# Kernel optimization log

Measured on AMD Instinct MI355X. Metric: run time of the kernel, lower is better.

The kernel has to match this reference:

```python
import math
import jax, jax.numpy as jnp
from jax import lax

D_MODEL = 1024
BATCH = 4
SEQ = 4096
DEPTH = 1
DEC_BATCH = 32
DEC_SEQ = 1
PAST_LEN = 16384

SSM_WIDTH = D_MODEL
SSM_GROUP = 16
SSM_GROUPS = SSM_WIDTH // SSM_GROUP
SSM_STATE = 64
SSM_CHUNK = 128
DT_MIN = 0.001
DT_MAX = 0.1
HEAD_DIM = 64
HEADS_PER_GROUP = 4
DIL_WINDOWS = (128, 512, 2048)
DIL_RATES = (1, 4, 16)
N_DIL_GROUPS = 3
ATTN_HEADS = N_DIL_GROUPS * HEADS_PER_GROUP
ATTN_WIDTH = ATTN_HEADS * HEAD_DIM
SLOT_WIDTH = HEADS_PER_GROUP * HEAD_DIM
Q_BLOCK = 128
ALIBI_MAX_EXP = 8.0
D_FF = 2816
RMS_EPS = 1e-6
IN_WIDTH = SSM_WIDTH + 3 * ATTN_WIDTH + 2 * D_MODEL


F32 = jnp.float32


def _rmsnorm(x, w):
    x32 = x.astype(F32)
    y = x32 * lax.rsqrt(jnp.mean(x32 * x32, axis=-1, keepdims=True) + RMS_EPS)
    return (y * w.astype(F32)).astype(x.dtype)


def _swiglu(h, w_gate, w_up, w_down):
    return (jax.nn.silu(h @ w_gate) * (h @ w_up)) @ w_down


def _cmul(ar, ai, br, bi):
    return ar * br - ai * bi, ar * bi + ai * br


def _scan_op(e1, e2):
    a1r, a1i, b1r, b1i = e1
    a2r, a2i, b2r, b2i = e2
    ar, ai = _cmul(a2r, a2i, a1r, a1i)
    br, bi = _cmul(a2r, a2i, b1r, b1i)
    return ar, ai, br + b2r, bi + b2i


def _s5_discretise(lambda_re, lambda_im, b_re, b_im, log_dt):
    lr = jnp.minimum(lambda_re.astype(F32), -1e-4)
    li = lambda_im.astype(F32)
    dt = jnp.exp(log_dt.astype(F32))[:, None]
    mag = jnp.exp(lr * dt)
    abar_re = mag * jnp.cos(li * dt)
    abar_im = mag * jnp.sin(li * dt)
    nr = abar_re - 1.0
    ni = abar_im
    den = lr * lr + li * li
    fr = (nr * lr + ni * li) / den
    fi = (ni * lr - nr * li) / den
    bbar_re, bbar_im = _cmul(fr[..., None], fi[..., None], b_re.astype(F32), b_im.astype(F32))
    return abar_re, abar_im, bbar_re, bbar_im


def _s5_scan(u, h0_re, h0_im, abar_re, abar_im, bbar_re, bbar_im, c_re, c_im):
    bt, length = u.shape[:2]
    chunk = SSM_CHUNK if length % SSM_CHUNK == 0 else length
    n_chunks = length // chunk
    uc = u.reshape(bt, n_chunks, chunk, SSM_GROUPS, SSM_GROUP).swapaxes(0, 1)
    a_shape = (bt, chunk, SSM_GROUPS, SSM_STATE)
    ar = jnp.broadcast_to(abar_re, a_shape)
    ai = jnp.broadcast_to(abar_im, a_shape)
    c_re32 = c_re.astype(F32)
    c_im32 = c_im.astype(F32)

    def step(carry, u_blk):
        hr, hi = carry
        br = jnp.einsum('btgc,gpc->btgp', u_blk, bbar_re)
        bi = jnp.einsum('btgc,gpc->btgp', u_blk, bbar_im)
        pr, pi, sr, si = lax.associative_scan(_scan_op, (ar, ai, br, bi), axis=1)
        xr = pr * hr[:, None] - pi * hi[:, None] + sr
        xi = pr * hi[:, None] + pi * hr[:, None] + si
        y = jnp.einsum('btgp,gkp->btgk', xr, c_re32) - jnp.einsum('btgp,gkp->btgk', xi, c_im32)
        return (xr[:, -1], xi[:, -1]), y

    (hr, hi), ys = lax.scan(step, (h0_re, h0_im), uc)
    return ys.swapaxes(0, 1).reshape(bt, length, SSM_WIDTH), hr, hi


def _dilated_attention(q, kv, q_pos, window, dilation, slopes):
    dist = jnp.arange(window // dilation + 1, dtype=jnp.int32) * dilation
    penalty = slopes[:, None] * dist.astype(F32)[None, :]

    def attend(q_blk, pos_blk):
        idx = pos_blk[:, None] - dist[None, :]
        valid = idx >= 0
        kv_g = jnp.take(kv, jnp.maximum(idx, 0), axis=1)
        s = jnp.einsum('bqhd,bqkhd->bhqk', q_blk, kv_g[:, :, :, 0], preferred_element_type=F32)
        s = s - penalty[None, :, None, :]
        s = jnp.where(valid[None, None], s, -jnp.inf)
        m = jnp.max(s, axis=-1, keepdims=True)
        p = jnp.exp(s - m)
        den = jnp.sum(p, axis=-1, keepdims=True)
        o = jnp.einsum('bhqk,bqkhd->bqhd', (p / den).astype(kv.dtype), kv_g[:, :, :, 1])
        lse = (m + jnp.log(den))[..., 0].transpose(0, 2, 1)
        return o, lse

    bt, lq = q.shape[:2]
    if lq % Q_BLOCK == 0 and lq > Q_BLOCK:
        nb = lq // Q_BLOCK
        qb = q.reshape(bt, nb, Q_BLOCK, HEADS_PER_GROUP, HEAD_DIM).swapaxes(0, 1)
        pb = q_pos.reshape(nb, Q_BLOCK)
        o, lse = lax.map(lambda a: attend(a[0], a[1]), (qb, pb))
        o = o.swapaxes(0, 1).reshape(bt, lq, HEADS_PER_GROUP, HEAD_DIM)
        lse = lse.swapaxes(0, 1).reshape(bt, lq, HEADS_PER_GROUP)
        return o, lse
    return attend(q, q_pos)


def _layer(x, h0_re, h0_im, kv_past, keep_rows, p, slopes):
    bt, length = x.shape[:2]
    x = x + 0.5 * _swiglu(_rmsnorm(x, p['ffn1_norm']), p['ffn1_w_gate'], p['ffn1_w_up'], p['ffn1_w_down'])
    h = _rmsnorm(x, p['mix_norm'])
    z = h @ p['w_in']
    cuts = [SSM_WIDTH, SSM_WIDTH + ATTN_WIDTH, SSM_WIDTH + 2 * ATTN_WIDTH,
            SSM_WIDTH + 3 * ATTN_WIDTH, SSM_WIDTH + 3 * ATTN_WIDTH + D_MODEL]
    u_a, q, k, v, g_a, g_b = jnp.split(z, cuts, axis=-1)

    abar_re, abar_im, bbar_re, bbar_im = _s5_discretise(
        p['ssm_lambda_re'], p['ssm_lambda_im'], p['ssm_b_re'], p['ssm_b_im'], p['ssm_log_dt'])
    u32 = u_a.astype(F32)
    y_ssm, hr, hi = _s5_scan(u32, h0_re.astype(F32), h0_im.astype(F32),
                             abar_re, abar_im, bbar_re, bbar_im, p['ssm_c_re'], p['ssm_c_im'])
    y_ssm = jax.nn.gelu(y_ssm + p['ssm_d'].astype(F32) * u32).astype(x.dtype)
    y_a = y_ssm * jax.nn.sigmoid(y_ssm @ p['w_glu'])

    hs = (bt, length, N_DIL_GROUPS, HEADS_PER_GROUP, HEAD_DIM)
    q = _rmsnorm(q.reshape(hs), p['q_gain']) * (HEAD_DIM ** -0.5)
    k = _rmsnorm(k.reshape(hs), p['k_gain'])
    kv_new = jnp.stack([k, v.reshape(hs)], axis=3)
    outs, lses, new_kv = [], [], []
    for g in range(N_DIL_GROUPS):
        kv_g = kv_new[:, :, g]
        if kv_past is None:
            kv_all = kv_g
            offset = 0
        else:
            kv_all = jnp.concatenate([kv_past[g].astype(kv_g.dtype), kv_g], axis=1)
            offset = kv_past[g].shape[1]
        pos = offset + jnp.arange(length, dtype=jnp.int32)
        o, lse = _dilated_attention(q[:, :, g], kv_all, pos, DIL_WINDOWS[g], DIL_RATES[g], slopes[g])
        outs.append(o)
        lses.append(lse)
        new_kv.append(kv_all[:, kv_all.shape[1] - keep_rows[g]:])
    mix_w = jax.nn.softmax(jnp.stack(lses, axis=0), axis=0)
    o_b = jnp.sum(mix_w[..., None] * jnp.stack(outs, axis=0).astype(F32), axis=0)
    o_b = o_b.astype(x.dtype).reshape(bt, length, SLOT_WIDTH)

    merged = jax.nn.sigmoid(g_a) * (y_a @ p['w_proj_a']) + jax.nn.sigmoid(g_b) * (o_b @ p['w_proj_b'])
    x = x + merged @ p['w_out']
    x = x + 0.5 * _swiglu(_rmsnorm(x, p['ffn2_norm']), p['ffn2_w_gate'], p['ffn2_w_up'], p['ffn2_w_down'])
    return x, hr.astype(h0_re.dtype), hi.astype(h0_im.dtype), new_kv


def setup_inputs(seed: int = 0) -> dict:
    key = jax.random.key(seed)
    ks = iter(jax.random.split(key, 40))
    nrm = lambda shape, s: jax.random.normal(next(ks), shape, F32) * s
    L = DEPTH
    inp = {}
    inp['x_prompt'] = nrm((BATCH, SEQ, D_MODEL), 1.0)
    inp['x_sample'] = nrm((DEC_BATCH, DEC_SEQ, D_MODEL), 1.0)
    inp['state_ssm_re'] = nrm((L, DEC_BATCH, SSM_GROUPS, SSM_STATE), 0.5)
    inp['state_ssm_im'] = nrm((L, DEC_BATCH, SSM_GROUPS, SSM_STATE), 0.5)
    for w in DIL_WINDOWS:
        inp['cache_kv_w%d' % w] = nrm((L, DEC_BATCH, min(w, PAST_LEN), 2, HEADS_PER_GROUP, HEAD_DIM), 1.0)
    inp['ffn1_norm'] = 1.0 + nrm((L, D_MODEL), 0.02)
    inp['ffn1_w_gate'] = nrm((L, D_MODEL, D_FF), D_MODEL ** -0.5)
    inp['ffn1_w_up'] = nrm((L, D_MODEL, D_FF), D_MODEL ** -0.5)
    inp['ffn1_w_down'] = nrm((L, D_FF, D_MODEL), D_FF ** -0.5)
    inp['mix_norm'] = 1.0 + nrm((L, D_MODEL), 0.02)
    inp['w_in'] = nrm((L, D_MODEL, IN_WIDTH), D_MODEL ** -0.5)
    inp['ssm_lambda_re'] = -0.5 + nrm((L, SSM_GROUPS, SSM_STATE), 0.01)
    inp['ssm_lambda_im'] = jnp.pi * jnp.arange(SSM_STATE, dtype=F32) + nrm((L, SSM_GROUPS, SSM_STATE), 0.01)
    inp['ssm_b_re'] = nrm((L, SSM_GROUPS, SSM_STATE, SSM_GROUP), (2 * SSM_GROUP) ** -0.5)
    inp['ssm_b_im'] = nrm((L, SSM_GROUPS, SSM_STATE, SSM_GROUP), (2 * SSM_GROUP) ** -0.5)
    inp['ssm_c_re'] = nrm((L, SSM_GROUPS, SSM_GROUP, SSM_STATE), SSM_STATE ** -0.5)
    inp['ssm_c_im'] = nrm((L, SSM_GROUPS, SSM_GROUP, SSM_STATE), SSM_STATE ** -0.5)
    inp['ssm_d'] = nrm((L, SSM_WIDTH), 1.0)
    inp['ssm_log_dt'] = jax.random.uniform(next(ks), (L, SSM_GROUPS), F32,
                                           minval=math.log(DT_MIN), maxval=math.log(DT_MAX))
    inp['w_glu'] = nrm((L, SSM_WIDTH, SSM_WIDTH), SSM_WIDTH ** -0.5)
    inp['q_gain'] = 1.0 + nrm((L, HEAD_DIM), 0.02)
    inp['k_gain'] = 1.0 + nrm((L, HEAD_DIM), 0.02)
    inp['w_proj_a'] = nrm((L, SSM_WIDTH, D_MODEL), SSM_WIDTH ** -0.5)
    inp['w_proj_b'] = nrm((L, SLOT_WIDTH, D_MODEL), SLOT_WIDTH ** -0.5)
    inp['w_out'] = nrm((L, D_MODEL, D_MODEL), D_MODEL ** -0.5)
    inp['ffn2_norm'] = 1.0 + nrm((L, D_MODEL), 0.02)
    inp['ffn2_w_gate'] = nrm((L, D_MODEL, D_FF), D_MODEL ** -0.5)
# ... rest of the reference not shown
```

## Files before the change

### kernel.hip

```cpp
#include <hip/hip_runtime.h>
#include <cstdio>
#include <cstdint>

#define LAS __attribute__((address_space(3)))
#define GAS __attribute__((address_space(1)))
typedef unsigned short bf16;
typedef short bf16x8 __attribute__((ext_vector_type(8)));
typedef short s16x4 __attribute__((ext_vector_type(4)));
typedef float f32x2 __attribute__((ext_vector_type(2)));
typedef float f32x4 __attribute__((ext_vector_type(4)));
typedef float f32x16 __attribute__((ext_vector_type(16)));
typedef unsigned u32x2 __attribute__((ext_vector_type(2)));
typedef unsigned u32x4 __attribute__((ext_vector_type(4)));

constexpr int DM = 1024, NBATCH = 4, SEQ = 4096, MPR = NBATCH * SEQ, NSMP = 32, MP = MPR + 256, FF = 2816, NIN = 5376;
constexpr int NG = 64, GC = 16, NPS = 64, CH = 32, NCH = SEQ / CH;
constexpr int HD = 64, AW = 768, SW = 256;
constexpr float RMS_EPS = 1e-6f;
constexpr int NWAVES = 8;

constexpr size_t O_YP = 0, O_YS = O_YP + (size_t)MPR * DM, O_PSR = O_YS + (size_t)NSMP * DM, O_PSI = O_PSR + 4 * 64 * 64,
                 O_PKV0 = O_PSI + 4 * 64 * 64, O_PKV1 = O_PKV0 + (size_t)4 * 128 * 512, O_PKV2 = O_PKV1 + (size_t)4 * 512 * 512,
                 O_SSR = O_PKV2 + (size_t)4 * 2048 * 512, O_SSI = O_SSR + 32 * 64 * 64, O_SKV0 = O_SSI + 32 * 64 * 64,
                 O_SKV1 = O_SKV0 + (size_t)32 * 128 * 512, O_SKV2 = O_SKV1 + (size_t)32 * 512 * 512, O_END = O_SKV2 + (size_t)32 * 2048 * 512;
// ... 111 lines not shown
            const unsigned og = xb_add(&bar[XB_TOP], 1u);
            const unsigned tg = og / nx;
            if (og + 1u == (tg + 1u) * nx) xb_add(&bar[XB_TOPGEN], 1u);
            else XB_SPIN(xb_ld(&bar[XB_TOPGEN]) == tg, bar);
            __builtin_amdgcn_fence(__ATOMIC_ACQUIRE, "agent");
            xb_add(&bar[XB_XGEN(b.x)], 1u);
            asm volatile("s_waitcnt vmcnt(0)" ::: "memory");
        } else {
            XB_SPIN(xb_ld(&bar[XB_XGEN(b.x)]) == gen, bar);
            __builtin_amdgcn_fence(__ATOMIC_ACQUIRE, "agent");
            asm volatile("s_waitcnt vmcnt(0)" ::: "memory");
        }
    }
    __syncthreads();
}

namespace ge {
constexpr int BM = 256, BK = 64, HALF = 128, HTB = HALF * BK * 2;
__host__ __device__ __forceinline__ int lds_byte(int r, int c) { const int st = (r >> 4) * 2 + (c >> 5), rr = r & 15, cc = c & 31, ob = rr * 64 + cc * 2; return st * 1024 + (ob ^ (((ob >> 9) & 1) << 5)); }
__host__ __device__ __forceinline__ void stage_rc(int b, int& R, int& C) { const int st = b / 1024, sb = b % 1024, swz = sb ^ (((sb >> 9) & 1) << 5); R = (st >> 1) * 16 + swz / 64; C = (st & 1) * 32 + (swz % 64) / 2; }
__host__ __device__ __forceinline__ int perm32(int rho) { const int n = rho >> 4, i = rho & 15; return 8 * (i >> 2) + 4 * n + (i & 3); }

struct Seg { const char* A; const char* B; int nt, flags, geo, pm, pn, aux, bjmask; };
struct GeoDesc { int lda, ldb, toep; };

template <class Epi, class Sched, int NGEO>
__device__ __forceinline__ void gemm_phase(LAS unsigned char* lds, const Sched& S, const Epi& E, const GeoDesc (&gd)[NGEO]) {
    const int tid = threadIdx.x, wid = __builtin_amdgcn_readfirstlane(tid >> 6), lane = tid & 63, wr = wid >> 2, wc = wid & 3, fr = lane & 15, fq = lane >> 4;
    unsigned vA[NGEO][2], vB[NGEO][2]; int kstB[NGEO], hsA[NGEO], hsB[NGEO];
#pragma unroll
    for (int g = 0; g < NGEO; ++g) {
#pragma unroll
        for (int i = 0; i < 2; ++i) { int R, C; stage_rc(tid * 16 + i * 8192, R, C); const int Rb = (R & ~31) + perm32(R & 31);
            vA[g][i] = (unsigned)(R * gd[g].lda + C * 2);
            vB[g][i] = gd[g].toep ? (unsigned)((((Rb >> 4) - (C >> 4) + 15) * 256 + (Rb & 15) * 16 + (C & 15)) * 2) : (unsigned)(Rb * gd[g].ldb + C * 2); }
        kstB[g] = gd[g].toep ? -2048 : 128; hsA[g] = HALF * gd[g].lda; hsB[g] = gd[g].toep ? 4096 : HALF * gd[g].ldb;
    }
    const unsigned ldsw = (unsigned)wid * 1024u;
    const int aoff = lds_byte(wr * 64 + fr, fq * 8), boff = lds_byte(wc * 32 + fr, fq * 8);
#define GE_SA(b, h) (((b) * 2 + (h)) * HTB)
#define GE_SB(b, h) ((4 + (b) * 2 + (h)) * HTB)
#define GE_VA(g, i) (NGEO == 1 ? vA[0][i] : ((g) ? vA[NGEO - 1][i] : vA[0][i]))
#define GE_VB(g, i) (NGEO == 1 ? vB[0][i] : ((g) ? vB[NGEO - 1][i] : vB[0][i]))
#define GE_KSB(g) (NGEO == 1 ? kstB[0] : ((g) ? kstB[NGEO - 1] : kstB[0]))
#define GE_HSA(g) (NGEO == 1 ? hsA[0] : ((g) ? hsA[NGEO - 1] : hsA[0]))
#define GE_HSB(g) (NGEO == 1 ? hsB[0] : ((g) ? hsB[NGEO - 1] : hsB[0]))
#define GE_STAGE(bufoff, gbase, v0, v1) do { \
        __builtin_amdgcn_global_load_lds((const unsigned*)((const char*)(gbase) + (v0)), (LAS unsigned*)(lds + (bufoff) + ldsw), 16, 0, 0); \
        __builtin_amdgcn_global_load_lds((const unsigned*)((const char*)(gbase) + (v1)), (LAS unsigned*)(lds + (bufoff) + ldsw + 8192), 16, 0, 0); } while (0)
#define GE_STAGE_A(bufoff, gbase, g) GE_STAGE(bufoff, gbase, GE_VA(g, 0), GE_VA(g, 1))
#define GE_STAGE_B(bufoff, gbase, g) GE_STAGE(bufoff, gbase, GE_VB(g, 0), GE_VB(g, 1))
#define GE_LDA(dst, b, h) do { _Pragma("unroll") for (int m = 0; m < 4; ++m) _Pragma("unroll") for (int k = 0; k < 2; ++k) dst[m][k] = *(const LAS bf16x8*)(lds + GE_SA(b, h) + aoff + m * 2048 + k * 1024); } while (0)
#define GE_LDB(dst, b, h) do { _Pragma("unroll") for (int n = 0; n < 2; ++n) _Pragma("unroll") for (int k = 0; k < 2; ++k) dst[n][k] = *(const LAS bf16x8*)(lds + GE_SB(b, h) + boff + n * 2048 + k * 1024); } while (0)
#define GE_MMA(ai, bj, At, Bt) do { __builtin_amdgcn_s_setprio(1); _Pragma("unroll") for (int m = 0; m < 4; ++m) _Pragma("unroll") for (int n = 0; n < 2; ++n) _Pragma("unroll") for (int k = 0; k < 2; ++k) \
        acc[ai][bj][m][n] = __builtin_amdgcn_mfma_f32_16x16x32_bf16(Bt[n][k], At[m][k], acc[ai][bj][m][n], 0, 0, 0); __builtin_amdgcn_s_setprio(0); } while (0)
#define GE_WAIT_V(n) asm volatile("s_waitcnt vmcnt(" #n ")" ::: "memory")
#define GE_WAIT_L(n) asm volatile("s_waitcnt lgkmcnt(" #n ")" ::: "memory")
#define GE_BAR __builtin_amdgcn_s_barrier()
#define GE_SCHED __builtin_amdgcn_sched_barrier(0)
// ... 20 lines not shown
    for (;;) {
        const bool has_next = S.seg(si + 1, nxt);
        const char* nA = has_next ? nxt.A : cA; const char* nB = has_next ? nxt.B : cB; const int ng = has_next ? nxt.geo : cg;
        const int nt = cur.nt;
        for (int t = 0; t < nt; t += 2) {
            const bool last = (t == nt - 2);
            const int g2 = last ? ng : cg;
            const char* a1 = cA + (size_t)(t + 1) * 128;
            const char* a2 = last ? nA : cA + (size_t)(t + 2) * 128;
            const char* b2 = last ? nB : cB + (long)(t + 2) * GE_KSB(cg);
            const char* a3 = a2 + 128; const char* b3 = b2 + GE_KSB(g2);
            GE_LDB(B0, 0, 0); GE_LDB(B1, 0, 1); GE_SCHED; GE_LDA(At, 0, 0); GE_STAGE_A(GE_SA(1, 1), a1 + GE_HSA(cg), cg);
            GE_WAIT_V(8); GE_WAIT_L(0); GE_BAR; GE_MMA(0, 0, At, B0); GE_MMA(0, 1, At, B1); GE_BAR; GE_SCHED;
            GE_LDA(At, 0, 1); GE_STAGE_B(GE_SB(0, 0), b2, g2); GE_STAGE_B(GE_SB(0, 1), b2 + GE_HSB(g2), g2); GE_STAGE_A(GE_SA(0, 0), a2, g2);
            GE_WAIT_V(8); GE_WAIT_L(0); GE_BAR; GE_MMA(1, 0, At, B0); GE_MMA(1, 1, At, B1); GE_BAR; GE_SCHED;
            GE_LDB(B0, 1, 0); GE_LDB(B1, 1, 1); GE_SCHED; GE_LDA(At, 1, 0); GE_STAGE_A(GE_SA(0, 1), a2 + GE_HSA(g2), g2);
            GE_WAIT_V(8); GE_WAIT_L(0); GE_BAR; GE_MMA(0, 0, At, B0); GE_MMA(0, 1, At, B1); GE_BAR; GE_SCHED;
            GE_LDA(At, 1, 1); GE_STAGE_B(GE_SB(1, 0), b3, g2); GE_STAGE_B(GE_SB(1, 1), b3 + GE_HSB(g2), g2); GE_STAGE_A(GE_SA(1, 0), a3, g2);
            GE_WAIT_V(8); GE_WAIT_L(0); GE_BAR; GE_MMA(1, 0, At, B0); GE_MMA(1, 1, At, B1); GE_BAR; GE_SCHED;
        }
        const bool epi = (cur.flags & 1) != 0;
        if (epi) {
            if (wr == 0) GE_BAR;
            E.template run<2, 4>(acc, cur, wr, wc, fr, fq);
        }
        if (!has_next) break;
        if (epi) {
#pragma unroll
            for (int a = 0; a < 2; ++a)
#pragma unroll
                for (int b = 0; b < 2; ++b)
#pragma unroll
                    for (int m = 0; m < 4; ++m)
#pragma unroll
                        for (int n = 0; n < 2; ++n) acc[a][b][m][n] = (f32x4){0.f, 0.f, 0.f, 0.f};
        }
        cur = nxt; cA = nA; cB = nB; cg = ng; ++si;
        if (epi) { if (wr == 1) GE_BAR; }
    }
    GE_WAIT_V(0);
    GE_BAR;
#undef GE_SA
#undef GE_SB
#undef GE_VA
#undef GE_VB
#undef GE_KSB
#undef GE_HSA
#undef GE_HSB
#undef GE_STAGE
#undef GE_STAGE_A
#undef GE_STAGE_B
#undef GE_LDA
#undef GE_LDB
#undef GE_MMA
#undef GE_WAIT_V
#undef GE_WAIT_L
#undef GE_BAR
#undef GE_SCHED
}

struct StdSched {
    const char* A; const char* B; size_t atile, btile; int nM, nN, nt, nwg, G, c;
    __device__ void init(const void* A_, int lda, const void* B_, int ldb, int M, int N, int K, int G_, int c_) {
        A = (const char*)A_; B = (const char*)B_; atile = (size_t)BM * lda; btile = (size_t)BM * ldb; nM = M / BM; nN = N / BM; nt = K / BK; nwg = nM * nN; G = G_; c = c_; }
// ... 335 lines not shown
                        *(GAS u32x4*)(V + (size_t)row * AW + grp * 256 + wc * 64 + d0) = pack8(v[bj][0], v[bj][1]);
                        if (vd) { *(GAS f32x4*)(vd + wc * 64 + d0) = v[bj][0]; *(GAS f32x4*)(vd + wc * 64 + d0 + 4) = v[bj][1]; } }
                } else {
                    bf16* G = pn < 17 ? GA : GB; const int cb = 256 * (pn < 17 ? pn - 13 : pn - 17);
#pragma unroll
                    for (int bj = 0; bj < 2; ++bj) { f32x4 s0, s1;
#pragma unroll
                        for (int i = 0; i < 4; ++i) { s0[i] = sigmoidf_(v[bj][0][i]); s1[i] = sigmoidf_(v[bj][1][i]); }
                        *(GAS u32x4*)(G + (size_t)row * DM + cb + cl0 + 32 * bj) = pack8(s0, s1); }
                } }
    }
};
struct EpiState {
    float* SST;
    template <int AI_N = 2, int M_N = 4> __device__ __forceinline__ void run(const AccT& acc, const ge::Seg& u, int wr, int wc, int fr, int fq) const {
        const int r0 = u.pm * 256 + wr * 64 + fr;
#pragma unroll
        for (int ai = 0; ai < AI_N; ++ai)
#pragma unroll
            for (int m = 0; m < M_N; ++m) { float* d = SST + ((size_t)u.aux * 512 + r0 + ai * 128 + m * 16) * 128 + wc * 32 + 8 * fq;
                *(GAS f32x4*)d = acc[ai][0][m][0]; *(GAS f32x4*)(d + 4) = acc[ai][0][m][1]; }
    }
};
struct EpiSsmY {
    bf16* YS;
    template <int AI_N = 2, int M_N = 4> __device__ __forceinline__ void run(const AccT& acc, const ge::Seg& u, int wr, int wc, int fr, int fq) const {
        const int g = u.aux, r0 = u.pm * 256 + wr * 64 + fr;
#pragma unroll
        for (int ai = 0; ai < AI_N; ++ai)
#pragma unroll
            for (int m = 0; m < M_N; ++m) { const int r = r0 + ai * 128 + m * 16, b = r >> 7, chunk = r & 127;
#pragma unroll
                for (int bj = 0; bj < 2; ++bj) { const int slot = 128 * bj + 32 * wc + 8 * fq, tp = 16 * u.pn + (slot >> 4), co0 = slot & 15;
                    f32x4 y0 = acc[ai][bj][m][0], y1 = acc[ai][bj][m][1];
#pragma unroll
                    for (int i = 0; i < 4; ++i) { y0[i] = gelu_tanh(y0[i]); y1[i] = gelu_tanh(y1[i]); }
                    const size_t tok = (size_t)b * SEQ + chunk * CH + tp;
                    *(GAS u32x4*)(YS + tok * DM + g * 16 + co0) = pack8(y0, y1); } }
    }
};
template <int MODE> struct EpiElem {
    const bf16* P; const bf16* Q2; bf16* O;
    template <int AI_N = 2, int M_N = 4> __device__ __forceinline__ void run(const AccT& acc, const ge::Seg& u, int wr, int wc, int fr, int fq) const {
        const int row0 = u.pm * 256 + wr * 64 + fr, col0 = u.pn * 256 + wc * 32 + 8 * fq;
#pragma unroll
        for (int ai = 0; ai < AI_N; ++ai) {
// ... 167 lines not shown
#pragma unroll
    for (int j = 0; j < 5; ++j)
#pragma unroll
        for (int sp = 0; sp < 2; ++sp) {
            u32x4 pw; pw.x = cvt_pk_bf16(st[j][8 * sp + 0] * inv, st[j][8 * sp + 1] * inv); pw.y = cvt_pk_bf16(st[j][8 * sp + 2] * inv, st[j][8 * sp + 3] * inv);
            pw.z = cvt_pk_bf16(st[j][8 * sp + 4] * inv, st[j][8 * sp + 5] * inv); pw.w = cvt_pk_bf16(st[j][8 * sp + 6] * inv, st[j][8 * sp + 7] * inv);
            const bf16x8 pa = __builtin_bit_cast(bf16x8, pw);
#pragma unroll
            for (int db = 0; db < 2; ++db) {
                LAS unsigned char* vp = lds + ATT_V + (32 * w + 32 * j + 16 * sp + 4 * h + qq) * ATT_RB + (32 * db + 16 * gsel + 4 * pp) * 2;
                const s16x4 lo = __builtin_bit_cast(s16x4, __builtin_amdgcn_ds_read_tr16_b64_v4i16((LAS s16x4*)vp));
                const s16x4 hi = __builtin_bit_cast(s16x4, __builtin_amdgcn_ds_read_tr16_b64_v4i16((LAS s16x4*)(vp + 8 * ATT_RB)));
                const bf16x8 vb = (bf16x8){lo[0], lo[1], lo[2], lo[3], hi[0], hi[1], hi[2], hi[3]};
                o[db] = __builtin_amdgcn_mfma_f32_32x32x16_bf16(pa, vb, o[db], 0, 0, 0); } }
    const int odd = lane & 1;
    bf16* OG = (bf16*)(F.ws + WS_OG) + (size_t)g * MPR * SW + hc * 64 + ((lane & 31) - odd) + 32 * odd;
#pragma unroll
    for (int rg = 0; rg < 16; ++rg) { const int qrow = (rg & 3) + 8 * (rg >> 2) + 4 * h; const size_t tok = (size_t)b * SEQ + (size_t)(i0 + 32 * w + qrow) * d + r;
        const float p0 = __shfl_xor(o[0][rg], 1), p1 = __shfl_xor(o[1][rg], 1);
        *(GAS unsigned*)(OG + tok * SW) = odd ? cvt_pk_bf16(p1, o[1][rg]) : cvt_pk_bf16(o[0][rg], p0); }
    __syncthreads();
}
constexpr size_t WS_SOG = WS_US + 128 * 1024, WS_SLSE = WS_US + 256 * 1024;
__device__ __forceinline__ void attn_sample_task(Frame& F, int task) {
    const int g = task % 3, sh = task / 3, sb = sh >> 2, hc = sh & 3, lane = F.lane;
    LAS float* qs = (LAS float*)(F.lds + F.wave * 2048);
    LAS float* ps = qs + 64;
    const int W = 128 << (2 * g), d = 1 << (2 * g);
    const float* cache = FIN(4 + g) + (size_t)sb * W * 512;
    const float* newkv = F.out + (g == 0 ? O_SKV0 : g == 1 ? O_SKV1 : O_SKV2) + ((size_t)(sb * W + W - 1) * 2) * 256;
    const bf16* Qs = (const bf16*)(F.ws + WS_Q) + (size_t)(MPR + sb) * AW + g * 256 + hc * 64;
    qs[lane] = bf2f(Qs[lane]);
    LDS_WAIT(); asm volatile("" ::: "memory");
    const float slope = alibi_slope(g, hc);
    float s0 = -3.0e38f, s1 = -3.0e38f, s2 = -3.0e38f;
#pragma unroll 1
    for (int sl = 0; sl < 3; ++sl) { const int j = lane + 64 * sl; float sc = -3.0e38f;
        if (j <= 128) { const float* kr = (j == 0) ? newkv + hc * 64 : cache + (size_t)(W - j * d) * 512 + hc * 64; f32x4 kk[16];
#pragma unroll
            for (int c = 0; c < 16; ++c) kk[c] = *(const GAS f32x4*)(kr + 4 * c);
            float dot = 0.f;
#pragma unroll
            for (int c = 0; c < 16; ++c) { const f32x4 qq = *(const LAS f32x4*)(qs + 4 * c); dot += (kk[c][0] * qq[0] + kk[c][1] * qq[1]) + (kk[c][2] * qq[2] + kk[c][3] * qq[3]); }
            sc = dot - slope * (float)(j * d); }
        s0 = (sl == 0) ? sc : s0; s1 = (sl == 1) ? sc : s1; s2 = (sl == 2) ? sc : s2; }
    const float m = wave_max(fmaxf(fmaxf(s0, s1), s2));
    const float p0 = __expf(s0 - m), p1 = __expf(s1 - m), p2 = __expf(s2 - m);
    const float den = wave_sum(p0 + p1 + p2);
    ps[lane] = p0; ps[64 + lane] = p1; ps[128 + lane] = p2;
    LDS_WAIT(); asm volatile("" ::: "memory");
    const int kg = lane >> 4, dc = lane & 15;
    f32x4 o = (f32x4){0.f, 0.f, 0.f, 0.f};
#pragma unroll 1
    for (int i0 = 0; i0 < 33; i0 += 11) { f32x4 vv[11]; float pj[11];
#pragma unroll
        for (int k = 0; k < 11; ++k) { const int j = 4 * (i0 + k) + kg; const bool ok = j <= 128; const int jj = ok ? j : 0;
            const float* vr = (jj == 0) ? newkv + 256 + hc * 64 : cache + (size_t)(W - jj * d) * 512 + 256 + hc * 64;
            vv[k] = *(const GAS f32x4*)(vr + 4 * dc); pj[k] = ok ? ps[jj] : 0.f; }
#pragma unroll
        for (int k = 0; k < 11; ++k) o += pj[k] * vv[k]; }
#pragma unroll
    for (int c = 0; c < 4; ++c) { o[c] += __shfl_xor(o[c], 16); o[c] += __shfl_xor(o[c], 32); }
    LDS_WAIT(); asm volatile("" ::: "memory");
    if (lane < 16) *(GAS f32x4*)((float*)(F.ws + WS_SOG) + (size_t)(sh * 3 + g) * 64 + 4 * dc) = o * (1.0f / den);
    if (lane == 0) ((float*)(F.ws + WS_SLSE))[sh * 3 + g] = m + __logf(den);
}
__device__ __forceinline__ void sample_mix(Frame& F) {
    const int gt = F.bid * (NWAVES * 64) + F.tid;
    if (gt < NSMP * 4 * 64) { const int sh = gt >> 6, dim = gt & 63, sb = sh >> 2, hc = sh & 3;
        const float lv = ((const float*)(F.ws + WS_SLSE))[sh * 3 + (F.lane % 3)];
        const float l0 = __shfl(lv, 0), l1 = __shfl(lv, 1), l2 = __shfl(lv, 2);
        const float mx = fmaxf(fmaxf(l0, l1), l2); const float w0 = __expf(l0 - mx), w1 = __expf(l1 - mx), w2 = __expf(l2 - mx);
        const float* og = (const float*)(F.ws + WS_SOG) + (size_t)sh * 3 * 64 + dim;
        const float ob = (w0 * og[0] + w1 * og[64] + w2 * og[128]) / (w0 + w1 + w2);
        ((bf16*)(F.ws + WS_OB))[(size_t)(MPR + sb) * SW + hc * 64 + dim] = (bf16)f2bf(ob); }
}

__device__ __forceinline__ void p5_combine(Frame& F) {
    const size_t gt = (size_t)F.bid * (NWAVES * 64) + F.tid, NT = (size_t)F.G * NWAVES * 64;
    const float* LSE = (const float*)(F.ws + WS_LSE); const GAS u32x2* OG = (const GAS u32x2*)(F.ws + WS_OG); bf16* OB = (bf16*)(F.ws + WS_OB);
    for (size_t e = gt; e < (size_t)MPR * 64; e += NT) { const size_t tok = e >> 6; const int hc = (int)(e >> 4) & 3;
        const float l0 = LSE[tok * 4 + hc], l1 = LSE[((size_t)MPR + tok) * 4 + hc], l2 = LSE[((size_t)2 * MPR + tok) * 4 + hc];
        const float mx = fmaxf(fmaxf(l0, l1), l2); const float w0 = __expf(l0 - mx), w1 = __expf(l1 - mx), w2 = __expf(l2 - mx); const float inv = 1.0f / (w0 + w1 + w2);
        const u32x2 aw = OG[e], bw = OG[(size_t)MPR * 64 + e], cw = OG[(size_t)2 * MPR * 64 + e];
        const f32x4 a = (f32x4){bflo(aw.x), bfhi(aw.x), bflo(aw.y), bfhi(aw.y)}, b = (f32x4){bflo(bw.x), bfhi(bw.x), bflo(bw.y), bfhi(bw.y)}, c = (f32x4){bflo(cw.x), bfhi(cw.x), bflo(cw.y), bfhi(cw.y)};
        const f32x4 o = (w0 * a + w1 * b + w2 * c) * inv;
        u32x2 pk; pk.x = cvt_pk_bf16(o[0], o[1]); pk.y = cvt_pk_bf16(o[2], o[3]);
        *(GAS u32x2*)(OB + e * 4) = pk; }
}
__device__ __forceinline__ void p5_carry(Frame& F, int g, int b) {
    const int p = F.lane;
    const float* sp = (const float*)(F.ws + WS_SSMP);
    const float ar = sp[SSMP_A32 / 4 + (g * 64 + p) * 2], ai = sp[SSMP_A32 / 4 + (g * 64 + p) * 2 + 1];
    const float* SST = (const float*)(F.ws + WS_SST) + ((size_t)g * 512 + b * 128) * 128; bf16* HS = (bf16*)(F.ws + WS_HS) + ((size_t)g * 512 + b * 128) * 128;
    float hr = 0.f, hi = 0.f;
    for (int cb = 0; cb < NCH; cb += 16) { float sr[16], si[16];
#pragma unroll
        for (int k = 0; k < 16; ++k) { sr[k] = SST[(size_t)(cb + k) * 128 + p]; si[k] = SST[(size_t)(cb + k) * 128 + 64 + p]; }
#pragma unroll
        for (int k = 0; k < 16; ++k) { HS[(size_t)(cb + k) * 128 + p] = (bf16)f2bf(hr); HS[(size_t)(cb + k) * 128 + 64 + p] = (bf16)f2bf(hi);
            const float nr = ar * hr - ai * hi + sr[k], ni = ar * hi + ai * hr + si[k]; hr = nr; hi = ni; } }
    F.out[O_PSR + (size_t)(b * 64 + g) * 64 + p] = hr; F.out[O_PSI + (size_t)(b * 64 + g) * 64 + p] = hi;
}
__device__ __forceinline__ void p5_sample_ssm(Frame& F, int sb, int g) {
    const int p = F.lane;
    const float* sp = (const float*)(F.ws + WS_SSMP);
    const float ar = sp[SSMP_A1 / 4 + (g * 64 + p) * 2], ai = sp[SSMP_A1 / 4 + (g * 64 + p) * 2 + 1];
    const float h0r = FIN(2)[(size_t)(sb * 64 + g) * 64 + p], h0i = FIN(3)[(size_t)(sb * 64 + g) * 64 + p];
    const float uval = ((const float*)(F.ws + WS_US))[(size_t)sb * DM + g * 16 + (p & 15)];
    float bur = 0.f, bui = 0.f;
#pragma unroll
    for (int c = 0; c < 16; ++c) { const float uc = __shfl(uval, c); const float* bb = sp + SSMP_BB / 4 + ((size_t)(g * 64 + p) * 16 + c) * 2; bur += bb[0] * uc; bui += bb[1] * uc; }
    const float hr = ar * h0r - ai * h0i + bur, hi = ar * h0i + ai * h0r + bui;
    F.out[O_SSR + (size_t)(sb * 64 + g) * 64 + p] = hr; F.out[O_SSI + (size_t)(sb * 64 + g) * 64 + p] = hi;
    float yv = 0.f;
#pragma unroll
    for (int co = 0; co < 16; ++co) { const float cr = FIN(17)[(size_t)(g * 16 + co) * 64 + p], ci = FIN(18)[(size_t)(g * 16 + co) * 64 + p];
        const float t = wave_sum(cr * hr - ci * hi); if (p == co) yv = t; }
    if (p < 16) { const float y = yv + FIN(19)[g * 16 + p] * uval; ((bf16*)(F.ws + WS_YSM))[(size_t)(MPR + sb) * DM + g * 16 + p] = (bf16)f2bf(gelu_tanh(y)); }
}

struct Sched2 { ge::StdSched a, b; int na;
    __device__ __forceinline__ bool seg(int i, ge::Seg& s) const { if (i < na) return a.seg(i, s); if (!b.seg(i - na, s)) return false; s.geo = 1; return true; } };
template <class EA, class EB> struct Epi2 { EA e0; EB e1;
    template <int AI_N = 2, int M_N = 4> __device__ __forceinline__ void run(const AccT& acc, const ge::Seg& u, int wr, int wc, int fr, int fq) const {
        if (u.geo == 0) e0.template run<AI_N, M_N>(acc, u, wr, wc, fr, fq); else e1.template run<AI_N, M_N>(acc, u, wr, wc, fr, fq); } };

constexpr int N_PHASES = 12;
__global__ void __launch_bounds__(NWAVES * 64, 2) fwd_kernel(Args args) {
    extern __shared__ __attribute__((aligned(16))) unsigned char lds_raw[];
    Frame F;
    F.lds = (LAS unsigned char*)lds_raw;
    F.tid = threadIdx.x; F.lane = F.tid & 63; F.wave = __builtin_amdgcn_readfirstlane(F.tid >> 6);
    F.G = gridDim.x; F.bid = blockIdx.x;
    F.a = &args; F.out = args.out; F.ws = args.ws;
    volatile LAS unsigned* MISC = (volatile LAS unsigned*)(F.lds + MISC_OFF);
    for (int u = F.tid; u < (LDS_BYTES - LDSCTL_OFF) / 4; u += NWAVES * 64) ((LAS unsigned*)(F.lds + LDSCTL_OFF))[u] = 0u;
    __syncthreads();
    const int lo = args.ph_lo, hi = args.ph_hi;
    const bool use_bar = (hi - lo) > 1;
    XcdBarrier bar; bar.bar = (unsigned*)(F.ws + WS_CTL) + CW_BAR; bar.x = 0; bar.st = nullptr;
    if (use_bar) bar = xcd_barrier_post((unsigned*)(F.ws + WS_CTL) + CW_BAR, MISC + 8);
// ... 16 lines not shown
    } SEAM(1);
    if (IN(2)) {
        ge::StdSched S; S.init(HID, FF * 2, F.ws + WS_WD1, FF * 2, MPR, DM, FF, F.G, F.bid);
        EpiResid<false> E{0.5f, XBF, SSP, nullptr, (float*)(F.ws + WS_SSPS)}; const ge::GeoDesc gd[1] = {{FF * 2, FF * 2, 0}};
        skinny_phase<true>(F, HID, FF, F.ws + WS_WD1, FF, DM, FF, E);
        if (F.G == 256 && F.bid < BG_NF) bg_copy(F, BGO_S2 + F.bid * BGW_S2, BGO_S2 + (F.bid + 1) * BGW_S2, F.wave, NWAVES);
        ge::gemm_phase<EpiResid<false>, ge::StdSched, 1>(F.lds, S, E, gd);
    } SEAM(2);
    if (IN(3)) {
        ge::StdSched S; S.init(XBF, DM * 2, F.ws + WS_WIN, DM * 2, MPR, NIN, DM, F.G, F.bid);
        fill_rstd(F, S, SSP, 16);
        EpiWin E{(const LAS float*)(F.lds + RSTAB_OFF), (bf16*)(F.ws + WS_U), (bf16*)(F.ws + WS_Q), (bf16*)(F.ws + WS_K), (bf16*)(F.ws + WS_V), (bf16*)(F.ws + WS_GA), (bf16*)(F.ws + WS_GB),
                 (float*)(F.ws + WS_US), FIN(22), FIN(23), F.out};
        EpiWin Es = E; Es.rs = (const LAS float*)(F.lds + RSTAB_S_OFF);
        const ge::GeoDesc gd[1] = {{DM * 2, DM * 2, 0}};
        skinny_phase<false>(F, XBF, DM, F.ws + WS_WIN, DM, NIN, DM, Es);
        ge::gemm_phase<EpiWin, ge::StdSched, 1>(F.lds, S, E, gd);
        if (F.G == 256 && F.bid >= 64) bg_copy(F, BGO_P3 + (F.bid - 64) * BGW_T, BGO_P3 + (F.bid - 63) * BGW_T, F.wave, NWAVES);
    } SEAM(3);
    const bool px = (F.G == 256) && IN(4) && IN(5) && IN(6);
    if (px) {
        if (F.bid < 128) {
            const int g = F.bid >> 1, pm = F.bid & 1;
            { StateSched S{(const char*)(F.ws + WS_U), (const char*)(F.ws + WS_W1T), F.G, F.bid}; EpiState E{(float*)(F.ws + WS_SST)};
              const ge::GeoDesc gd[1] = {{1024, 1024, 0}};
              ge::gemm_phase<EpiState, StateSched, 1>(F.lds, S, E, gd); }
            VM_WAIT(); __syncthreads();
            if (F.wave < 2) p5_carry(F, g, 2 * pm + F.wave);
            else if (F.wave < 5) attn_sample_task(F, F.bid * 3 + (F.wave - 2));
            else bg_copy(F, BGO_XS + F.bid * BGW_XS, BGO_XS + (F.bid + 1) * BGW_XS, F.wave - 5, 3);
            VM_WAIT(); __syncthreads();
            { SsmYSchedB S{(const char*)(F.ws + WS_HS), (const char*)(F.ws + WS_BH), (const char*)(F.ws + WS_U), (const char*)(F.ws + WS_KT), F.bid};
              EpiSsmY E{(bf16*)(F.ws + WS_YSM)};
              const ge::GeoDesc gd[2] = {{256, 256, 0}, {1024, 0, 1}};
              ge::gemm_phase<EpiSsmY, SsmYSchedB, 2>(F.lds, S, E, gd); }
        } else {
            for (int it = F.bid - 128; it < 768; it += 128) attn_item(F, it);
            for (int t = (F.bid - 128) * NWAVES + F.wave; t < NSMP * NG; t += 128 * NWAVES) p5_sample_ssm(F, t >> 6, t & 63);
            bg_copy(F, BGO_XA + (F.bid - 128) * BGW_XA, BGO_XA + (F.bid - 127) * BGW_XA, F.wave, NWAVES);
        }
    } else {
    if (IN(4)) {
        { StateSched S{(const char*)(F.ws + WS_U), (const char*)(F.ws + WS_W1T), F.G, F.bid}; EpiState E{(float*)(F.ws + WS_SST)};
          const ge::GeoDesc gd[1] = {{1024, 1024, 0}};
          ge::gemm_phase<EpiState, StateSched, 1>(F.lds, S, E, gd); }
        __syncthreads();
        for (int it = F.bid; it < 768; it += F.G) attn_item(F, it);
    } SEAM(4);
    if (IN(5)) {
        for (int t = F.bid * NWAVES + F.wave; t < NSMP * NG; t += F.G * NWAVES) p5_sample_ssm(F, t >> 6, t & 63);
        if (F.wave == 0) for (int u = F.bid; u < 256; u += F.G) p5_carry(F, u >> 2, u & 3);
        if (F.wave == 1 || F.wave == 2) for (int t = (F.wave - 1) * F.G + F.bid; t < NSMP * 4 * 3; t += 2 * F.G) attn_sample_task(F, t);
        if (F.G == 256 && F.wave >= 3) { if (F.bid < 128) bg_copy(F, BGO_XS + F.bid * BGW_XS, BGO_XS + (F.bid + 1) * BGW_XS, F.wave - 3, NWAVES - 3);
                                         else bg_copy(F, BGO_XA + (F.bid - 128) * BGW_XA, BGO_XA + (F.bid - 127) * BGW_XA, F.wave - 3, NWAVES - 3); }
    } SEAM(5);
    if (IN(6)) {
        SsmYSched S{(const char*)(F.ws + WS_HS), (const char*)(F.ws + WS_BH), (const char*)(F.ws + WS_U), (const char*)(F.ws + WS_KT), F.G, F.bid};
        EpiSsmY E{(bf16*)(F.ws + WS_YSM)};
        const ge::GeoDesc gd[2] = {{256, 256, 0}, {1024, 0, 1}};
        ge::gemm_phase<EpiSsmY, SsmYSched, 2>(F.lds, S, E, gd);
    }
    }
    SEAM(6);
    if (IN(7)) {
        p5_combine(F); sample_mix(F);
        ge::StdSched S; S.init(F.ws + WS_YSM, DM * 2, F.ws + WS_WGLU, DM * 2, MPR, DM, DM, F.G, F.bid);
        EpiElem<0> E{(const bf16*)(F.ws + WS_YSM), nullptr, (bf16*)(F.ws + WS_YA)}; const ge::GeoDesc gd[1] = {{DM * 2, DM * 2, 0}};
        skinny_phase<true>(F, F.ws + WS_YSM, DM, F.ws + WS_WGLU, DM, DM, DM, E);
        if (F.G == 256 && F.bid < BG_NF) bg_copy(F, BGO_S7 + F.bid * BGW_S7, BGO_S7 + (F.bid + 1) * BGW_S7, F.wave, NWAVES);
        ge::gemm_phase<EpiElem<0>, ge::StdSched, 1>(F.lds, S, E, gd);
    } SEAM(7);
    if (IN(8)) {
        ge::StdSched S0; S0.init(F.ws + WS_OB, SW * 2, F.ws + WS_WPB, SW * 2, MPR, DM, SW, F.G, F.bid);
        ge::StdSched S1; S1.init(F.ws + WS_YA, DM * 2, F.ws + WS_WPA, DM * 2, MPR, DM, DM, F.G, F.bid);
        EpiElem<1> E0{(const bf16*)(F.ws + WS_GB), nullptr, (bf16*)(F.ws + WS_TB)};
// ... 61 lines not shown
```

Baseline: 998.1 us.

## Keep chunk-state GEMM results in LDS for carry scan; restructure sample attention loads

The fused-phase state GEMM now drains its accumulators into swizzled LDS instead of writing fp32 states to global workspace, and a new LDS-reading carry scan consumes them directly. This avoids a global write/read round trip and the vmem wait between the two steps. The B operand half-stride is set to zero via a new bdup flag. Sample attention is rewritten to read bf16 Q straight from global, issue all key and value loads up front with a fixed unrolled layout, and use a caller-supplied LDS scratch. Sample SSM loads B and C coefficients into registers before the reductions. The risks are higher register pressure and LDS capacity or aliasing conflicts with the scratch regions.

```diff
diff --git a/kernel.hip b/kernel.hip
--- a/kernel.hip
+++ b/kernel.hip
@@ -157,9 +157,9 @@
 __host__ __device__ __forceinline__ int perm32(int rho) { const int n = rho >> 4, i = rho & 15; return 8 * (i >> 2) + 4 * n + (i & 3); }
 
 struct Seg { const char* A; const char* B; int nt, flags, geo, pm, pn, aux, bjmask; };
-struct GeoDesc { int lda, ldb, toep; };
-
-template <class Epi, class Sched, int NGEO>
+struct GeoDesc { int lda, ldb, toep, bdup; };
+
+template <class Epi, class Sched, int NGEO, bool DRAIN = false>
 __device__ __forceinline__ void gemm_phase(LAS unsigned char* lds, const Sched& S, const Epi& E, const GeoDesc (&gd)[NGEO]) {
     const int tid = threadIdx.x, wid = __builtin_amdgcn_readfirstlane(tid >> 6), lane = tid & 63, wr = wid >> 2, wc = wid & 3, fr = lane & 15, fq = lane >> 4;
     unsigned vA[NGEO][2], vB[NGEO][2]; int kstB[NGEO], hsA[NGEO], hsB[NGEO];
@@ -169,7 +169,7 @@
         for (int i = 0; i < 2; ++i) { int R, C; stage_rc(tid * 16 + i * 8192, R, C); const int Rb = (R & ~31) + perm32(R & 31);
             vA[g][i] = (unsigned)(R * gd[g].lda + C * 2);
             vB[g][i] = gd[g].toep ? (unsigned)((((Rb >> 4) - (C >> 4) + 15) * 256 + (Rb & 15) * 16 + (C & 15)) * 2) : (unsigned)(Rb * gd[g].ldb + C * 2); }
-        kstB[g] = gd[g].toep ? -2048 : 128; hsA[g] = HALF * gd[g].lda; hsB[g] = gd[g].toep ? 4096 : HALF * gd[g].ldb;
+        kstB[g] = gd[g].toep ? -2048 : 128; hsA[g] = HALF * gd[g].lda; hsB[g] = gd[g].toep ? 4096 : (gd[g].bdup ? 0 : HALF * gd[g].ldb);
     }
     const unsigned ldsw = (unsigned)wid * 1024u;
     const int aoff = lds_byte(wr * 64 + fr, fq * 8), boff = lds_byte(wc * 32 + fr, fq * 8);
@@ -236,7 +236,7 @@
         const bool epi = (cur.flags & 1) != 0;
         if (epi) {
             if (wr == 0) GE_BAR;
-            E.template run<2, 4>(acc, cur, wr, wc, fr, fq);
+            if (!(DRAIN && !has_next)) E.template run<2, 4>(acc, cur, wr, wc, fr, fq);
         }
         if (!has_next) break;
         if (epi) {
@@ -254,6 +254,7 @@
     }
     GE_WAIT_V(0);
     GE_BAR;
+    if constexpr (DRAIN) E.drain(acc, cur, wr, wc, fr, fq, lds);
 #undef GE_SA
 #undef GE_SB
 #undef GE_VA
@@ -635,6 +636,16 @@
                 *(GAS f32x4*)d = acc[ai][0][m][0]; *(GAS f32x4*)(d + 4) = acc[ai][0][m][1]; }
     }
 };
+struct EpiStateLds {
+    template <int AI_N = 2, int M_N = 4> __device__ __forceinline__ void run(const AccT&, const ge::Seg&, int, int, int, int) const {}
+    __device__ __forceinline__ void drain(const AccT& acc, const ge::Seg&, int wr, int wc, int fr, int fq, LAS unsigned char* lds) const {
+#pragma unroll
+        for (int ai = 0; ai < 2; ++ai)
+#pragma unroll
+            for (int m = 0; m < 4; ++m) { const int row = ai * 128 + wr * 64 + m * 16 + fr, sl = (wc * 32 + 8 * fq) ^ (8 * fr);
+                LAS float* d = (LAS float*)lds + row * 128 + sl; *(LAS f32x4*)d = acc[ai][0][m][0]; *(LAS f32x4*)(d + 4) = acc[ai][0][m][1]; }
+    }
+};
 struct EpiSsmY {
     bf16* YS;
     template <int AI_N = 2, int M_N = 4> __device__ __forceinline__ void run(const AccT& acc, const ge::Seg& u, int wr, int wc, int fr, int fq) const {
@@ -848,48 +859,60 @@
     __syncthreads();
 }
 constexpr size_t WS_SOG = WS_US + 128 * 1024, WS_SLSE = WS_US + 256 * 1024;
-__device__ __forceinline__ void attn_sample_task(Frame& F, int task) {
+__device__ __forceinline__ void attn_sample_task(Frame& F, int task, int scr) {
     const int g = task % 3, sh = task / 3, sb = sh >> 2, hc = sh & 3, lane = F.lane;
-    LAS float* qs = (LAS float*)(F.lds + F.wave * 2048);
-    LAS float* ps = qs + 64;
+    LAS float* ps = (LAS float*)(F.lds + scr);
     const int W = 128 << (2 * g), d = 1 << (2 * g);
     const float* cache = FIN(4 + g) + (size_t)sb * W * 512;
     const float* newkv = F.out + (g == 0 ? O_SKV0 : g == 1 ? O_SKV1 : O_SKV2) + ((size_t)(sb * W + W - 1) * 2) * 256;
     const bf16* Qs = (const bf16*)(F.ws + WS_Q) + (size_t)(MPR + sb) * AW + g * 256 + hc * 64;
-    qs[lane] = bf2f(Qs[lane]);
-    LDS_WAIT(); asm volatile("" ::: "memory");
     const float slope = alibi_slope(g, hc);
-    float s0 = -3.0e38f, s1 = -3.0e38f, s2 = -3.0e38f;
-#pragma unroll 1
-    for (int sl = 0; sl < 3; ++sl) { const int j = lane + 64 * sl; float sc = -3.0e38f;
-        if (j <= 128) { const float* kr = (j == 0) ? newkv + hc * 64 : cache + (size_t)(W - j * d) * 512 + hc * 64; f32x4 kk[16];
-#pragma unroll
-            for (int c = 0; c < 16; ++c) kk[c] = *(const GAS f32x4*)(kr + 4 * c);
-            float dot = 0.f;
-#pragma unroll
-            for (int c = 0; c < 16; ++c) { const f32x4 qq = *(const LAS f32x4*)(qs + 4 * c); dot += (kk[c][0] * qq[0] + kk[c][1] * qq[1]) + (kk[c][2] * qq[2] + kk[c][3] * qq[3]); }
-            sc = dot - slope * (float)(j * d); }
-        s0 = (sl == 0) ? sc : s0; s1 = (sl == 1) ? sc : s1; s2 = (sl == 2) ? sc : s2; }
-    const float m = wave_max(fmaxf(fmaxf(s0, s1), s2));
-    const float p0 = __expf(s0 - m), p1 = __expf(s1 - m), p2 = __expf(s2 - m);
-    const float den = wave_sum(p0 + p1 + p2);
-    ps[lane] = p0; ps[64 + lane] = p1; ps[128 + lane] = p2;
-    LDS_WAIT(); asm volatile("" ::: "memory");
-    const int kg = lane >> 4, dc = lane & 15;
-    f32x4 o = (f32x4){0.f, 0.f, 0.f, 0.f};
-#pragma unroll 1
-    for (int i0 = 0; i0 < 33; i0 += 11) { f32x4 vv[11]; float pj[11];
-#pragma unroll
-        for (int k = 0; k < 11; ++k) { const int j = 4 * (i0 + k) + kg; const bool ok = j <= 128; const int jj = ok ? j : 0;
-            const float* vr = (jj == 0) ? newkv + 256 + hc * 64 : cache + (size_t)(W - jj * d) * 512 + 256 + hc * 64;
-            vv[k] = *(const GAS f32x4*)(vr + 4 * dc); pj[k] = ok ? ps[jj] : 0.f; }
-#pragma unroll
-        for (int k = 0; k < 11; ++k) o += pj[k] * vv[k]; }
-#pragma unroll
-    for (int c = 0; c < 4; ++c) { o[c] += __shfl_xor(o[c], 16); o[c] += __shfl_xor(o[c], 32); }
-    LDS_WAIT(); asm volatile("" ::: "memory");
-    if (lane < 16) *(GAS f32x4*)((float*)(F.ws + WS_SOG) + (size_t)(sh * 3 + g) * 64 + 4 * dc) = o * (1.0f / den);
-    if (lane == 0) ((float*)(F.ws + WS_SLSE))[sh * 3 + g] = m + __logf(den);
+    float s0, s1, s2;
+    {   u32x4 qw[8]; f32x4 k0[16], k1[16];
+        const float* kr0 = (lane == 0) ? newkv + hc * 64 : cache + (size_t)(W - lane * d) * 512 + hc * 64;
+        const float* kr1 = cache + (size_t)(W - (lane + 64) * d) * 512 + hc * 64;
+#pragma unroll
+        for (int c = 0; c < 8; ++c) qw[c] = *(const GAS u32x4*)(Qs + 8 * c);
+#pragma unroll
+        for (int c = 0; c < 16; ++c) { k0[c] = *(const GAS f32x4*)(kr0 + 4 * c); k1[c] = *(const GAS f32x4*)(kr1 + 4 * c); }
+        float d0 = 0.f, d1 = 0.f;
+#pragma unroll
+        for (int c = 0; c < 16; ++c) { const unsigned w0 = qw[c >> 1][(c & 1) * 2], w1 = qw[c >> 1][(c & 1) * 2 + 1];
+            const float q0 = bflo(w0), q1 = bfhi(w0), q2 = bflo(w1), q3 = bfhi(w1);
+            d0 += (k0[c][0] * q0 + k0[c][1] * q1) + (k0[c][2] * q2 + k0[c][3] * q3);
+            d1 += (k1[c][0] * q0 + k1[c][1] * q1) + (k1[c][2] * q2 + k1[c][3] * q3); }
+        s0 = d0 - slope * (float)(lane * d); s1 = d1 - slope * (float)((lane + 64) * d);
+        const float* kr2 = cache + hc * 64;
+        const int kg = lane >> 4, dc = lane & 15;
+        f32x4 va[16];
+#pragma unroll
+        for (int c = 0; c < 16; ++c) k0[c] = *(const GAS f32x4*)(kr2 + 4 * c);
+#pragma unroll
+        for (int k = 0; k < 16; ++k) { const int j = 4 * k + kg; const float* vr = (j == 0) ? newkv + 256 + hc * 64 : cache + (size_t)(W - j * d) * 512 + 256 + hc * 64; va[k] = *(const GAS f32x4*)(vr + 4 * dc); }
+        float d2 = 0.f;
+#pragma unroll
+        for (int c = 0; c < 16; ++c) { const unsigned w0 = qw[c >> 1][(c & 1) * 2], w1 = qw[c >> 1][(c & 1) * 2 + 1];
+            d2 += (k0[c][0] * bflo(w0) + k0[c][1] * bfhi(w0)) + (k0[c][2] * bflo(w1) + k0[c][3] * bfhi(w1)); }
+        s2 = (lane == 0) ? d2 - slope * (float)(128 * d) : -3.0e38f;
+        const float m = wave_max(fmaxf(fmaxf(s0, s1), s2));
+        const float p0 = __expf(s0 - m), p1 = __expf(s1 - m), p2 = __expf(s2 - m);
+        const float den = wave_sum(p0 + p1 + p2);
+        ps[lane] = p0; ps[64 + lane] = p1; ps[128 + lane] = p2;
+        LDS_WAIT(); asm volatile("" ::: "memory");
+        f32x4 vb[17];
+#pragma unroll
+        for (int k = 0; k < 17; ++k) { const int j = 4 * (16 + k) + kg; const int jj = j <= 128 ? j : 128; vb[k] = *(const GAS f32x4*)(cache + (size_t)(W - jj * d) * 512 + 256 + hc * 64 + 4 * dc); }
+        f32x4 o = (f32x4){0.f, 0.f, 0.f, 0.f};
+#pragma unroll
+        for (int k = 0; k < 16; ++k) o += ps[4 * k + kg] * va[k];
+#pragma unroll
+        for (int k = 0; k < 17; ++k) { const int j = 4 * (16 + k) + kg; o += (j <= 128 ? ps[j] : 0.f) * vb[k]; }
+#pragma unroll
+        for (int c = 0; c < 4; ++c) { o[c] += __shfl_xor(o[c], 16); o[c] += __shfl_xor(o[c], 32); }
+        LDS_WAIT(); asm volatile("" ::: "memory");
+        if (lane < 16) *(GAS f32x4*)((float*)(F.ws + WS_SOG) + (size_t)(sh * 3 + g) * 64 + 4 * dc) = o * (1.0f / den);
+        if (lane == 0) ((float*)(F.ws + WS_SLSE))[sh * 3 + g] = m + __logf(den);
+    }
 }
 __device__ __forceinline__ void sample_mix(Frame& F) {
     const int gt = F.bid * (NWAVES * 64) + F.tid;
@@ -928,22 +951,41 @@
             const float nr = ar * hr - ai * hi + sr[k], ni = ar * hi + ai * hr + si[k]; hr = nr; hi = ni; } }
     F.out[O_PSR + (size_t)(b * 64 + g) * 64 + p] = hr; F.out[O_PSI + (size_t)(b * 64 + g) * 64 + p] = hi;
 }
+__device__ __forceinline__ void p5_carry_lds(Frame& F, int g, int b, int bl) {
+    const int p = F.lane;
+    const float* sp = (const float*)(F.ws + WS_SSMP);
+    const float ar = sp[SSMP_A32 / 4 + (g * 64 + p) * 2], ai = sp[SSMP_A32 / 4 + (g * 64 + p) * 2 + 1];
+    const LAS float* SL = (const LAS float*)F.lds + (size_t)bl * 128 * 128; bf16* HS = (bf16*)(F.ws + WS_HS) + ((size_t)g * 512 + b * 128) * 128;
+    float hr = 0.f, hi = 0.f;
+    for (int cb = 0; cb < NCH; cb += 16) { float sr[16], si[16];
+#pragma unroll
+        for (int k = 0; k < 16; ++k) { sr[k] = SL[(cb + k) * 128 + (p ^ (8 * k))]; si[k] = SL[(cb + k) * 128 + ((64 + p) ^ (8 * k))]; }
+#pragma unroll
+        for (int k = 0; k < 16; ++k) { HS[(size_t)(cb + k) * 128 + p] = (bf16)f2bf(hr); HS[(size_t)(cb + k) * 128 + 64 + p] = (bf16)f2bf(hi);
+            const float nr = ar * hr - ai * hi + sr[k], ni = ar * hi + ai * hr + si[k]; hr = nr; hi = ni; } }
+    F.out[O_PSR + (size_t)(b * 64 + g) * 64 + p] = hr; F.out[O_PSI + (size_t)(b * 64 + g) * 64 + p] = hi;
+}
 __device__ __forceinline__ void p5_sample_ssm(Frame& F, int sb, int g) {
     const int p = F.lane;
     const float* sp = (const float*)(F.ws + WS_SSMP);
     const float ar = sp[SSMP_A1 / 4 + (g * 64 + p) * 2], ai = sp[SSMP_A1 / 4 + (g * 64 + p) * 2 + 1];
     const float h0r = FIN(2)[(size_t)(sb * 64 + g) * 64 + p], h0i = FIN(3)[(size_t)(sb * 64 + g) * 64 + p];
     const float uval = ((const float*)(F.ws + WS_US))[(size_t)sb * DM + g * 16 + (p & 15)];
+    const float dsk = FIN(19)[g * 16 + (p & 15)];
+    f32x4 bbv[8]; float cr[16], ci[16];
+#pragma unroll
+    for (int c = 0; c < 8; ++c) bbv[c] = *(const GAS f32x4*)(sp + SSMP_BB / 4 + (size_t)(g * 64 + p) * 32 + 4 * c);
+#pragma unroll
+    for (int co = 0; co < 16; ++co) { cr[co] = FIN(17)[(size_t)(g * 16 + co) * 64 + p]; ci[co] = FIN(18)[(size_t)(g * 16 + co) * 64 + p]; }
     float bur = 0.f, bui = 0.f;
 #pragma unroll
-    for (int c = 0; c < 16; ++c) { const float uc = __shfl(uval, c); const float* bb = sp + SSMP_BB / 4 + ((size_t)(g * 64 + p) * 16 + c) * 2; bur += bb[0] * uc; bui += bb[1] * uc; }
+    for (int c = 0; c < 16; ++c) { const float uc = __shfl(uval, c); bur += bbv[c >> 1][(c & 1) * 2] * uc; bui += bbv[c >> 1][(c & 1) * 2 + 1] * uc; }
     const float hr = ar * h0r - ai * h0i + bur, hi = ar * h0i + ai * h0r + bui;
     F.out[O_SSR + (size_t)(sb * 64 + g) * 64 + p] = hr; F.out[O_SSI + (size_t)(sb * 64 + g) * 64 + p] = hi;
     float yv = 0.f;
 #pragma unroll
-    for (int co = 0; co < 16; ++co) { const float cr = FIN(17)[(size_t)(g * 16 + co) * 64 + p], ci = FIN(18)[(size_t)(g * 16 + co) * 64 + p];
-        const float t = wave_sum(cr * hr - ci * hi); if (p == co) yv = t; }
-    if (p < 16) { const float y = yv + FIN(19)[g * 16 + p] * uval; ((bf16*)(F.ws + WS_YSM))[(size_t)(MPR + sb) * DM + g * 16 + p] = (bf16)f2bf(gelu_tanh(y)); }
+    for (int co = 0; co < 16; ++co) { const float t = wave_sum(cr[co] * hr - ci[co] * hi); if (p == co) yv = t; }
+    if (p < 16) { const float y = yv + dsk * uval; ((bf16*)(F.ws + WS_YSM))[(size_t)(MPR + sb) * DM + g * 16 + p] = (bf16)f2bf(gelu_tanh(y)); }
 }
 
 struct Sched2 { ge::StdSched a, b; int na;
@@ -1006,12 +1048,12 @@
     if (px) {
         if (F.bid < 128) {
             const int g = F.bid >> 1, pm = F.bid & 1;
-            { StateSched S{(const char*)(F.ws + WS_U), (const char*)(F.ws + WS_W1T), F.G, F.bid}; EpiState E{(float*)(F.ws + WS_SST)};
-              const ge::GeoDesc gd[1] = {{1024, 1024, 0}};
-              ge::gemm_phase<EpiState, StateSched, 1>(F.lds, S, E, gd); }
-            VM_WAIT(); __syncthreads();
-            if (F.wave < 2) p5_carry(F, g, 2 * pm + F.wave);
-            else if (F.wave < 5) attn_sample_task(F, F.bid * 3 + (F.wave - 2));
+            { StateSched S{(const char*)(F.ws + WS_U), (const char*)(F.ws + WS_W1T), F.G, F.bid}; EpiStateLds E{};
+              const ge::GeoDesc gd[1] = {{1024, 1024, 0, 1}};
+              ge::gemm_phase<EpiStateLds, StateSched, 1, true>(F.lds, S, E, gd); }
+            __syncthreads();
+            if (F.wave < 2) p5_carry_lds(F, g, 2 * pm + F.wave, F.wave);
+            else if (F.wave < 5) attn_sample_task(F, F.bid * 3 + (F.wave - 2), RSTAB_OFF + (F.wave - 2) * 1024);
             else bg_copy(F, BGO_XS + F.bid * BGW_XS, BGO_XS + (F.bid + 1) * BGW_XS, F.wave - 5, 3);
             VM_WAIT(); __syncthreads();
             { SsmYSchedB S{(const char*)(F.ws + WS_HS), (const char*)(F.ws + WS_BH), (const char*)(F.ws + WS_U), (const char*)(F.ws + WS_KT), F.bid};
@@ -1034,7 +1076,7 @@
     if (IN(5)) {
         for (int t = F.bid * NWAVES + F.wave; t < NSMP * NG; t += F.G * NWAVES) p5_sample_ssm(F, t >> 6, t & 63);
         if (F.wave == 0) for (int u = F.bid; u < 256; u += F.G) p5_carry(F, u >> 2, u & 3);
-        if (F.wave == 1 || F.wave == 2) for (int t = (F.wave - 1) * F.G + F.bid; t < NSMP * 4 * 3; t += 2 * F.G) attn_sample_task(F, t);
+        if (F.wave == 1 || F.wave == 2) for (int t = (F.wave - 1) * F.G + F.bid; t < NSMP * 4 * 3; t += 2 * F.G) attn_sample_task(F, t, F.wave * 2048);
         if (F.G == 256 && F.wave >= 3) { if (F.bid < 128) bg_copy(F, BGO_XS + F.bid * BGW_XS, BGO_XS + (F.bid + 1) * BGW_XS, F.wave - 3, NWAVES - 3);
                                          else bg_copy(F, BGO_XA + (F.bid - 128) * BGW_XA, BGO_XA + (F.bid - 127) * BGW_XA, F.wave - 3, NWAVES - 3); }
     } SEAM(5);
```

Result: no change. 981.7 us (-1.6%).
